# Optimization experiments

Hardware: AMD Instinct MI355X
Metric: run time of the kernel (lower is better)

## Reference

```python
"""Hybrid decoder trunk: interleaved MoBA block-sparse attention / Conformer convolution layers, each followed by a PEER product-key expert channel mixer.

Inputs: x (BATCH, SEQ, D_MODEL) float32 plus learned parameters (see setup_inputs).
Output: (BATCH, SEQ, D_MODEL).
Layer i uses mixer (i mod 2): 0 -> MoBA attention with a shared T5 relative-position bias, 1 -> Conformer convolution module.
Every layer: x += mixer(rmsnorm(x)); x += peer(rmsnorm(x)). Final rmsnorm.
"""
import math
import jax, jax.numpy as jnp
from jax import lax

D_MODEL = 1024
BATCH = 4
SEQ = 8192
DEPTH = 2

N_MIXERS = 2
N_HEADS = 16
HEAD_DIM = D_MODEL // N_HEADS
MOBA_BLOCK = 256
MOBA_TOPK = 3
Q_CHUNK = 64
REL_BUCKETS = 32
REL_MAX_DIST = 128
CONV_WIDTH = 31
PEER_HEADS = 8
PEER_NKEYS = 128
PEER_NEXPERTS = PEER_NKEYS * PEER_NKEYS
PEER_KEY_DIM = 256
PEER_HALF = PEER_KEY_DIM // 2
PEER_TOPK = 16
PEER_CHUNK = 128
EPS = 1e-6
NEG = -1e30


def rmsnorm(x, g):
    xf = x.astype(jnp.float32)
    y = xf * lax.rsqrt(jnp.mean(xf * xf, axis=-1, keepdims=True) + EPS)
    return (y * g.astype(jnp.float32)).astype(x.dtype)


def layernorm(x, g, b):
    xf = x.astype(jnp.float32)
    mu = jnp.mean(xf, axis=-1, keepdims=True)
    var = jnp.mean(jnp.square(xf - mu), axis=-1, keepdims=True)
    y = (xf - mu) * lax.rsqrt(var + EPS)
    return (y * g.astype(jnp.float32) + b.astype(jnp.float32)).astype(x.dtype)


def t5_bucket(dist):
    """dist = q_pos - k_pos (int32); causal T5 bucketing into REL_BUCKETS buckets."""
    max_exact = REL_BUCKETS // 2
    d = jnp.maximum(dist, 0)
    df = jnp.maximum(d, 1).astype(jnp.float32)
    large = max_exact + (jnp.log(df / max_exact) / math.log(REL_MAX_DIST / max_exact)
                         * (REL_BUCKETS - max_exact)).astype(jnp.int32)
    large = jnp.minimum(large, REL_BUCKETS - 1)
    return jnp.where(d < max_exact, d, large)


def moba_attention(h, w_qkv, w_o, rel_bias):
    B, S, D = h.shape
    qkv = h @ w_qkv
    q, k, v = jnp.split(qkv, 3, axis=-1)
    to_heads = lambda t: t.reshape(B, S, N_HEADS, HEAD_DIM).transpose(0, 2, 1, 3)
    q, k, v = to_heads(q), to_heads(k), to_heads(v)
    nb = -(-S // MOBA_BLOCK)
    pad = nb * MOBA_BLOCK - S
    k = jnp.pad(k, ((0, 0), (0, 0), (0, pad), (0, 0)))
    v = jnp.pad(v, ((0, 0), (0, 0), (0, pad), (0, 0)))
    k_blocks = k.reshape(B, N_HEADS, nb, MOBA_BLOCK, HEAD_DIM)
    v_blocks = v.reshape(B, N_HEADS, nb, MOBA_BLOCK, HEAD_DIM)
    k_mean = jnp.mean(k_blocks.astype(jnp.float32), axis=3).astype(k.dtype)
    n_sel = min(MOBA_TOPK, nb)
    scale = HEAD_DIM ** -0.5
    b_ix = jnp.arange(B)[:, None, None, None]
    h_ix = jnp.arange(N_HEADS)[:, None, None, None]
    blk_pos = jnp.arange(MOBA_BLOCK, dtype=jnp.int32)
    n_chunks = S // Q_CHUNK

    def chunk(c):
        q0 = c * Q_CHUNK
        own = q0 // MOBA_BLOCK
        qc = lax.dynamic_slice_in_dim(q, q0, Q_CHUNK, axis=2)
        q_pos = q0 + jnp.arange(Q_CHUNK, dtype=jnp.int32)
        gate = jnp.einsum('bhqd,bhnd->bhqn', qc, k_mean).astype(jnp.float32)
        past = jnp.arange(nb) < own
        gate = jnp.where(past, gate, NEG)
        _, sel = lax.top_k(gate, n_sel)
        sel_valid = sel < own
        k_sel = k_blocks[b_ix, jnp.arange(N_HEADS)[None, :, None, None], sel]
        v_sel = v_blocks[b_ix, jnp.arange(N_HEADS)[None, :, None, None], sel]
        s_sel = jnp.einsum('bhqd,bhqnkd->bhqnk', qc, k_sel).astype(jnp.float32) * scale
        k_pos_sel = sel[..., None] * MOBA_BLOCK + blk_pos
        bucket_sel = t5_bucket(q_pos[None, None, :, None, None] - k_pos_sel)
        bias_sel = rel_bias[h_ix[None], bucket_sel].astype(jnp.float32)
        s_sel = jnp.where(sel_valid[..., None], s_sel + bias_sel, NEG)
        k_own = lax.dynamic_slice_in_dim(k, own * MOBA_BLOCK, MOBA_BLOCK, axis=2)
        v_own = lax.dynamic_slice_in_dim(v, own * MOBA_BLOCK, MOBA_BLOCK, axis=2)
        s_own = jnp.einsum('bhqd,bhkd->bhqk', qc, k_own).astype(jnp.float32) * scale
        dist_own = q_pos[:, None] - (own * MOBA_BLOCK + blk_pos)[None, :]
        bias_own = rel_bias[:, t5_bucket(dist_own)].astype(jnp.float32)
        s_own = jnp.where(dist_own >= 0, s_own + bias_own[None], NEG)
        logits = jnp.concatenate([s_own, s_sel.reshape(B, N_HEADS, Q_CHUNK, n_sel * MOBA_BLOCK)], axis=-1)
        p = jax.nn.softmax(logits, axis=-1)
        p_own = p[..., :MOBA_BLOCK].astype(v.dtype)
        p_sel = p[..., MOBA_BLOCK:].reshape(B, N_HEADS, Q_CHUNK, n_sel, MOBA_BLOCK).astype(v.dtype)
        return (jnp.einsum('bhqk,bhkd->bhqd', p_own, v_own)
                + jnp.einsum('bhqnk,bhqnkd->bhqd', p_sel, v_sel))

    outs = lax.map(chunk, jnp.arange(n_chunks, dtype=jnp.int32))
    o = outs.transpose(1, 0, 3, 2, 4).reshape(B, S, D)
    return o @ w_o


def conformer_conv(h, w_pw1, b_pw1, w_dw, b_dw, ln_g, ln_b, w_pw2, b_pw2):
    a = h @ w_pw1 + b_pw1
    val, gate = jnp.split(a, 2, axis=-1)
    u = val * jax.nn.sigmoid(gate)
    u = lax.conv_general_dilated(u, w_dw[:, None, :], window_strides=(1,),
                                 padding=[(CONV_WIDTH - 1, 0)],
                                 dimension_numbers=('NWC', 'WIO', 'NWC'),
                                 feature_group_count=D_MODEL) + b_dw
    u = jax.nn.silu(layernorm(u, ln_g, ln_b))
    return u @ w_pw2 + b_pw2


def peer(h, w_pq, sub_keys, expert_u, expert_v):
    B, S, D = h.shape
    T = B * S
    xt = h.reshape(T, D)
    q = (xt @ w_pq).reshape(T, PEER_HEADS, 2, PEER_HALF)
    s = jnp.einsum('thcd,hcnd->thcn', q, sub_keys).astype(jnp.float32)
    top_s, top_i = lax.top_k(s, PEER_TOPK)
    cand_s = top_s[:, :, 0, :, None] + top_s[:, :, 1, None, :]
    cand_i = top_i[:, :, 0, :, None] * PEER_NKEYS + top_i[:, :, 1, None, :]
    best_s, best_pos = lax.top_k(cand_s.reshape(T, PEER_HEADS, PEER_TOPK * PEER_TOPK), PEER_TOPK)
    experts = jnp.take_along_axis(cand_i.reshape(T, PEER_HEADS, PEER_TOPK * PEER_TOPK), best_pos, axis=-1)
    gates = jax.nn.softmax(best_s, axis=-1)
    nc = T // PEER_CHUNK

    def chunk(args):
        xc, ec, gc = args
        u = expert_u[ec]
        act = jax.nn.gelu(jnp.einsum('cd,chkd->chk', xc, u))
        w = gc.astype(xc.dtype) * act
        return jnp.einsum('chk,chkd->cd', w, expert_v[ec])

    out = lax.map(chunk, (xt.reshape(nc, PEER_CHUNK, D),
                          experts.reshape(nc, PEER_CHUNK, PEER_HEADS, PEER_TOPK),
                          gates.reshape(nc, PEER_CHUNK, PEER_HEADS, PEER_TOPK)))
    return out.reshape(B, S, D)


def setup_inputs(seed: int = 0) -> dict:
    key = jax.random.key(seed)
    ks = jax.random.split(key, 24)
    n_attn = (DEPTH + 1) // 2
    n_conv = DEPTH // 2
    D = D_MODEL
    nrm = lambda k, shape, s: jax.random.normal(k, shape, jnp.float32) * s
    return {
        "x": nrm(ks[0], (BATCH, SEQ, D), 1.0),
        "rel_bias": nrm(ks[1], (N_HEADS, REL_BUCKETS), 0.2),
        "norm_mix": 1.0 + nrm(ks[2], (DEPTH, D), 0.05),
        "norm_ffn": 1.0 + nrm(ks[3], (DEPTH, D), 0.05),
        "attn_w_qkv": nrm(ks[4], (n_attn, D, 3 * D), D ** -0.5),
        "attn_w_o": nrm(ks[5], (n_attn, D, D), D ** -0.5),
        "conv_w_pw1": nrm(ks[6], (n_conv, D, 2 * D), D ** -0.5),
        "conv_b_pw1": nrm(ks[7], (n_conv, 2 * D), 0.01),
        "conv_w_dw": nrm(ks[8], (n_conv, CONV_WIDTH, D), CONV_WIDTH ** -0.5),
        "conv_b_dw": nrm(ks[9], (n_conv, D), 0.01),
        "conv_ln_g": 1.0 + nrm(ks[10], (n_conv, D), 0.05),
        "conv_ln_b": nrm(ks[11], (n_conv, D), 0.01),
        "conv_w_pw2": nrm(ks[12], (n_conv, D, D), D ** -0.5),
        "conv_b_pw2": nrm(ks[13], (n_conv, D), 0.01),
        "peer_w_q": nrm(ks[14], (DEPTH, D, PEER_HEADS * PEER_KEY_DIM), D ** -0.5),
        "peer_sub_keys": nrm(ks[15], (DEPTH, PEER_HEADS, 2, PEER_NKEYS, PEER_HALF), PEER_HALF ** -0.5),
        "peer_u": nrm(ks[16], (DEPTH, PEER_NEXPERTS, D), D ** -0.5),
        "peer_v": nrm(ks[17], (DEPTH, PEER_NEXPERTS, D), (PEER_HEADS * PEER_TOPK) ** -0.5),
        "norm_final": 1.0 + nrm(ks[18], (D,), 0.05),
    }


def reference(x, rel_bias, norm_mix, norm_ffn, attn_w_qkv, attn_w_o,
              conv_w_pw1, conv_b_pw1, conv_w_dw, conv_b_dw, conv_ln_g, conv_ln_b,
              conv_w_pw2, conv_b_pw2, peer_w_q, peer_sub_keys, peer_u, peer_v, norm_final):
    for i in range(DEPTH):
        h = rmsnorm(x, norm_mix[i])
        j = i // N_MIXERS
        if i % N_MIXERS == 0:
            mix = moba_attention(h, attn_w_qkv[j], attn_w_o[j], rel_bias)
        else:
            mix = conformer_conv(h, conv_w_pw1[j], conv_b_pw1[j], conv_w_dw[j], conv_b_dw[j],
                                 conv_ln_g[j], conv_ln_b[j], conv_w_pw2[j], conv_b_pw2[j])
        x = x + mix
        h = rmsnorm(x, norm_ffn[i])
        x = x + peer(h, peer_w_q[i], peer_sub_keys[i], peer_u[i], peer_v[i])
    return rmsnorm(x, norm_final)
```

## Files before the change

### kernel.hip

```cpp
#include <hip/hip_runtime.h>
#include <hip/hip_cooperative_groups.h>
#include <cstdio>
#include <cstdint>
namespace cg = cooperative_groups;

constexpr int BATCH = 4, SEQ = 8192, DM = 1024, NTOK = BATCH * SEQ;
constexpr int NHEAD = 16, HD = 64, MBLK = 256, NBLK = SEQ / MBLK;
constexpr int CONVW = 31;
constexpr int PH = 8, PNK = 128, PKD = 256, PHALF = 128, PTOPK = 16, NEXP = PNK * PNK;
constexpr float EPS = 1e-6f;
constexpr float LOG2E = 1.4426950408889634f;
constexpr float QSCALE = 0.125f * LOG2E;

constexpr int LDS_WTAB = 163328;
__device__ __forceinline__ int fresh_tid() {
    extern __shared__ __attribute__((aligned(16))) unsigned char lds_base_[];
    const unsigned hw = (unsigned)__builtin_amdgcn_s_getreg((5 << 11) | 4) & 63u;
    const int wv = __builtin_amdgcn_readfirstlane((int)*(volatile __attribute__((address_space(3))) unsigned*)((__attribute__((address_space(3))) unsigned char*)lds_base_ + LDS_WTAB + 4 * hw));
    int ln; asm volatile("v_mbcnt_lo_u32_b32 %0, -1, 0\n\tv_mbcnt_hi_u32_b32 %0, -1, %0" : "=v"(ln));
    int t = (wv << 6) | ln; asm volatile("" : "+v"(t)); return t; }
__device__ __forceinline__ int fresh_zero() { int z = 0; asm volatile("" : "+s"(z)); return z; }
namespace pg8 {
#define PG8_LAS __attribute__((address_space(3)))
typedef unsigned short bf16_t;
typedef short bf16x8 __attribute__((ext_vector_type(8)));
typedef float f32x4 __attribute__((ext_vector_type(4)));
typedef unsigned u32x4 __attribute__((ext_vector_type(4)));
constexpr int BM = 256, BK = 64, HALF = 128, HTB = HALF * BK * 2  , STAGE_BYTES = 8 * HTB, NXCD = 8, WGM = 8;

__host__ __device__ __forceinline__ int lds_byte(int r, int c) { const int st = (r >> 4) * 2 + (c >> 5), rr = r & 15, cc = c & 31, ob = rr * 64 + cc * 2; return st * 1024 + (ob ^ (((ob >> 9) & 1) << 5)); }
__host__ __device__ __forceinline__ void stage_rc(int b, int& R, int& C) { const int st = b / 1024, sb = b % 1024, swz = sb ^ (((sb >> 9) & 1) << 5); R = (st >> 1) * 16 + swz / 64; C = (st & 1) * 32 + (swz % 64) / 2; }
__host__ __device__ __forceinline__ int perm32(int rho) { const int n = rho >> 4, i = rho & 15; return 8 * (i >> 2) + 4 * n + (i & 3); }

struct Unit { int pm, pn; };
struct Gemm { const bf16_t* A; const bf16_t* Bt; int M, N, K; };

struct StaticOrder {
    int nM, nN, nwg, G, c;
    __host__ __device__ void init(int M, int N, int G_, int c_) { nM = M / BM; nN = N / BM; nwg = nM * nN; G = G_; c = c_; }
    __host__ __device__ bool next(int i, Unit& u) const {
        const long L = (long)i * G + c; if (L >= nwg) return false;
        int wgid = (int)L; { const int q = nwg / NXCD, r = nwg % NXCD, xcd = wgid % NXCD, off = wgid / NXCD; wgid = (xcd < r ? xcd * (q + 1) : r * (q + 1) + (xcd - r) * q) + off; }
        const int nig = WGM * nN, gid = wgid / nig, fm = gid * WGM, gsz = (nM - fm) < WGM ? (nM - fm) : WGM;
        u.pm = fm + ((wgid % nig) % gsz); u.pn = (wgid % nig) / gsz; return true;
    }
    __device__ __forceinline__ void a_ready(const Unit&) const {}
    __device__ __forceinline__ void done(const Unit&) const {}
};

__device__ __forceinline__ unsigned cvt_pk_bf16(float lo, float hi) { unsigned r; asm volatile("v_cvt_pk_bf16_f32 %0, %1, %2" : "=v"(r) : "v"(lo), "v"(hi)); return r; }
typedef unsigned u32x2 __attribute__((ext_vector_type(2)));
__device__ __forceinline__ void st16_wt(void* p, const u32x4 v) { asm volatile("global_store_dwordx4 %0, %1, off sc1\n\ts_nop 1" :: "v"(p), "v"(v) : "memory"); }
__device__ __forceinline__ u32x4 pack8(const f32x4 a, const f32x4 b) { u32x4 w; w.x = cvt_pk_bf16(a[0], a[1]); w.y = cvt_pk_bf16(a[2], a[3]); w.z = cvt_pk_bf16(b[0], b[1]); w.w = cvt_pk_bf16(b[2], b[3]); return w; }
__device__ __forceinline__ float slab_rinv(const float* slab, int row) {
    const f32x4* sp = (const f32x4*)(slab + (size_t)row * 16); const f32x4 a = sp[0], b = sp[1], c = sp[2], d = sp[3];
    const float s = ((a[0] + a[1]) + (a[2] + a[3])) + ((b[0] + b[1]) + (b[2] + b[3])) + ((c[0] + c[1]) + (c[2] + c[3])) + ((d[0] + d[1]) + (d[2] + d[3]));
// ... 20 lines not shown
};

struct EpiVT {
    static constexpr bool PERM = true, AFTER_DRAIN = false;
    bf16_t* VB; const float* rinv;
    __device__ __forceinline__ void operator()(const f32x4 (&acc)[2][2][4][2], const Unit& u, int wr, int wc, int fr, int fq) const {
        const int ch0 = u.pm * BM + wr * 64 + fr;
#pragma unroll
        for (int bj = 0; bj < 2; ++bj) { const int t0 = u.pn * BM + bj * HALF + wc * 32 + 8 * fq; const int b = t0 >> 13, s0 = t0 & 8191, g16 = s0 >> 4, hi8 = (s0 >> 3) & 1;
            const f32x4 r0 = *(const f32x4*)(rinv + t0), r1 = *(const f32x4*)(rinv + t0 + 4);
#pragma unroll
            for (int ai = 0; ai < 2; ++ai)
#pragma unroll
                for (int m = 0; m < 4; ++m) { const int ch = ch0 + ai * HALF + m * 16; const int head = ch >> 6, d = ch & 63;
                    bf16_t* base = VB + ((size_t)((b * 16 + head) * 512 + g16) * 1024 + d * 16);
                    const f32x4 v0 = acc[ai][bj][m][0] * r0, v1 = acc[ai][bj][m][1] * r1;
                    u32x2 w0, w1; w0.x = cvt_pk_bf16(v0[0], v0[1]); w0.y = cvt_pk_bf16(v0[2], v0[3]); w1.x = cvt_pk_bf16(v1[0], v1[1]); w1.y = cvt_pk_bf16(v1[2], v1[3]);
                    *(u32x2*)(base + (hi8 ? 4 : 0)) = w0; *(u32x2*)(base + (hi8 ? 12 : 8)) = w1; } }
    }
};

struct EpiRes {
    static constexpr bool PERM = true, AFTER_DRAIN = false;
    const bf16_t* resid; bf16_t* xb; unsigned* xq; float* xs; float* slab; const float* bias;
    __device__ __forceinline__ void operator()(const f32x4 (&acc)[2][2][4][2], const Unit& u, int wr, int wc, int fr, int fq) const {
        const int row0 = u.pm * BM + wr * 64 + fr;
#pragma unroll
        for (int ai = 0; ai < 2; ++ai)
#pragma unroll
            for (int m = 0; m < 4; ++m) { const int row = row0 + ai * HALF + m * 16; float ss = 0.f;
#pragma unroll
                for (int bj = 0; bj < 2; ++bj) { const int c0 = u.pn * BM + bj * HALF + wc * 32 + 8 * fq; const size_t off = (size_t)row * 1024 + c0;
                    const u32x4 rb = __builtin_nontemporal_load((const u32x4*)(resid + off));
                    f32x4 v0 = acc[ai][bj][m][0] + (f32x4){__uint_as_float(rb.x << 16), __uint_as_float(rb.x & 0xffff0000u), __uint_as_float(rb.y << 16), __uint_as_float(rb.y & 0xffff0000u)};
                    f32x4 v1 = acc[ai][bj][m][1] + (f32x4){__uint_as_float(rb.z << 16), __uint_as_float(rb.z & 0xffff0000u), __uint_as_float(rb.w << 16), __uint_as_float(rb.w & 0xffff0000u)};
                    if (bias) { v0 += *(const f32x4*)(bias + c0); v1 += *(const f32x4*)(bias + c0 + 4); }
                    *(u32x4*)(xb + off) = pack8(v0, v1);
                    {
                        float am = fmaxf(fmaxf(fmaxf(fabsf(v0[0]), fabsf(v0[1])), fmaxf(fabsf(v0[2]), fabsf(v0[3]))), fmaxf(fmaxf(fabsf(v1[0]), fabsf(v1[1])), fmaxf(fabsf(v1[2]), fabsf(v1[3]))));
                        am = fmaxf(am, __shfl_xor(am, 16)); am = fmaxf(am, __shfl_xor(am, 32));
                        const float inv = am > 0.f ? 119.0f / am : 0.f; unsigned hh = 0u, ll = 0u;
#pragma unroll
                        for (int i = 0; i < 8; ++i) { const int q8 = (int)rintf((i < 4 ? v0[i & 3] : v1[i & 3]) * inv); const int lo = ((q8 + 8) & 15) - 8; const int hi = (q8 - lo) >> 4;
                            hh |= ((unsigned)hi & 15u) << (4 * i); ll |= ((unsigned)lo & 15u) << (4 * i); }
                        u32x2 qq; qq.x = hh; qq.y = ll; *(u32x2*)(xq + ((size_t)row * 128 + (c0 >> 3)) * 2) = qq;
                        if (fq == 0) xs[(size_t)row * 32 + (c0 >> 5)] = am; }
                    ss += ((v0[0] * v0[0] + v0[1] * v0[1]) + (v0[2] * v0[2] + v0[3] * v0[3])) + ((v1[0] * v1[0] + v1[1] * v1[1]) + (v1[2] * v1[2] + v1[3] * v1[3])); }
                ss += __shfl_xor(ss, 16); ss += __shfl_xor(ss, 32);
                if (fq == 0) slab[(size_t)row * 16 + u.pn * 4 + wc] = ss; }
    }
};

struct EpiScale {
    static constexpr bool PERM = true, AFTER_DRAIN = false;
    bf16_t* O; int ldc; const float* slab; const float* rinv; bool nost = false;
    __device__ __forceinline__ void operator()(const f32x4 (&acc)[2][2][4][2], const Unit& u, int wr, int wc, int fr, int fq) const {
        const int row0 = u.pm * BM + wr * 64 + fr;
#pragma unroll
        for (int ai = 0; ai < 2; ++ai)
#pragma unroll
// ... 6 lines not shown
    }
};

struct EpiGlu {
    static constexpr bool PERM = true, AFTER_DRAIN = false;
    bf16_t* UG; const float* rinv; const float* bias;
    __device__ __forceinline__ void operator()(const f32x4 (&acc)[2][2][4][2], const Unit& u, int wr, int wc, int fr, int fq) const {
        const int row0 = u.pm * BM + wr * 64 + fr; const int cv = u.pn * HALF + wc * 32 + 8 * fq;
        f32x4 bv[2], bg[2];
#pragma unroll
        for (int n = 0; n < 2; ++n) { bv[n] = *(const f32x4*)(bias + cv + 4 * n); bg[n] = *(const f32x4*)(bias + 1024 + cv + 4 * n); }
#pragma unroll
        for (int ai = 0; ai < 2; ++ai)
#pragma unroll
            for (int m = 0; m < 4; ++m) { const int row = row0 + ai * HALF + m * 16; const float rs = slab_rinv(rinv, row); f32x4 o[2];
#pragma unroll
                for (int n = 0; n < 2; ++n) { const f32x4 a = acc[ai][0][m][n] * rs + bv[n], g = acc[ai][1][m][n] * rs + bg[n];
#pragma unroll
                    for (int i = 0; i < 4; ++i) o[n][i] = a[i] * __builtin_amdgcn_rcpf(1.0f + __builtin_amdgcn_exp2f(-1.4426950408889634f * g[i])); }
                *(u32x4*)(UG + (size_t)row * 1024 + cv) = pack8(o[0], o[1]); }
    }
};

template <class Epi, class Sched, bool ALIGN_EPI = false, bool SP2 = false>
__device__ __forceinline__ void gemm_phase(PG8_LAS unsigned char* lds, const Gemm g, const Sched& S, const Epi& E) {
    const int tid = fresh_tid(), wid = __builtin_amdgcn_readfirstlane(tid >> 6), lane = tid & 63, wr = wid >> 2, wc = wid & 3, fr = lane & 15, fq = lane >> 4;
    const int K = g.K, nt = K / BK;
    unsigned voffA[2], voffB[2];
#pragma unroll
    for (int i = 0; i < 2; ++i) { int R, C; stage_rc(tid * 16 + i * 8192, R, C); const int Rb = Epi::PERM ? ((R & ~31) + perm32(R & 31)) : R;
        voffA[i] = (unsigned)(R * K + C) * 2u; voffB[i] = (unsigned)(Rb * K + C) * 2u; }
    const size_t kstep = (size_t)(BK * 2);
    const size_t hstep = (size_t)HALF * K * 2;
    const size_t tstep = 2 * hstep;
    const unsigned ldsw = (unsigned)wid * 1024u;
    const int aoff = lds_byte(wr * 64 + fr, fq * 8), boff = lds_byte(wc * 32 + fr, fq * 8);
#define PG8_SA(b, h) (((b) * 2 + (h)) * HTB)
#define PG8_SB(b, h) ((4 + (b) * 2 + (h)) * HTB)
#define PG8_STAGE(bufoff, gbase, voff) do { _Pragma("unroll") for (int _i = 0; _i < 2; ++_i) \
        __builtin_amdgcn_global_load_lds((const unsigned*)((const char*)(gbase) + (voff)[_i]), (PG8_LAS unsigned*)(lds + (bufoff) + ldsw + _i * 8192), 16, 0, 0); } while (0)
#define PG8_LDA(dst, b, h) do { _Pragma("unroll") for (int m = 0; m < 4; ++m) _Pragma("unroll") for (int k = 0; k < 2; ++k) dst[m][k] = *(const PG8_LAS bf16x8*)(lds + PG8_SA(b, h) + aoff + m * 2048 + k * 1024); } while (0)
#define PG8_LDB(dst, b, h) do { _Pragma("unroll") for (int n = 0; n < 2; ++n) _Pragma("unroll") for (int k = 0; k < 2; ++k) dst[n][k] = *(const PG8_LAS bf16x8*)(lds + PG8_SB(b, h) + boff + n * 2048 + k * 1024); } while (0)
#define PG8_MMA(ai, bj, At, Bt) do { __builtin_amdgcn_s_setprio(1); _Pragma("unroll") for (int m = 0; m < 4; ++m) _Pragma("unroll") for (int n = 0; n < 2; ++n) _Pragma("unroll") for (int k = 0; k < 2; ++k) \
        acc[ai][bj][m][n] = __builtin_amdgcn_mfma_f32_16x16x32_bf16(Bt[n][k], At[m][k], acc[ai][bj][m][n], 0, 0, 0); __builtin_amdgcn_s_setprio(0); } while (0)
#define PG8_WAIT_V(n) asm volatile("s_waitcnt vmcnt(" #n ")" ::: "memory")
#define PG8_WAIT_L(n) asm volatile("s_waitcnt lgkmcnt(" #n ")" ::: "memory")
#define PG8_BAR __builtin_amdgcn_s_barrier()
#define PG8_SCHED __builtin_amdgcn_sched_barrier(0)
    Unit cur, nxt; int ui = 0;
    if (!S.next(0, cur)) return;
    f32x4 acc[2][2][4][2];
#pragma unroll
    for (int a = 0; a < 2; ++a)
#pragma unroll
        for (int b = 0; b < 2; ++b)
#pragma unroll
            for (int m = 0; m < 4; ++m)
#pragma unroll
                for (int n = 0; n < 2; ++n) acc[a][b][m][n] = (f32x4){0.f, 0.f, 0.f, 0.f};
    bf16x8 At[4][2], B0[2][2], B1[2][2];
    const char* cA = (const char*)g.A + (size_t)cur.pm * tstep; const char* cB = (const char*)g.Bt + (size_t)cur.pn * tstep;
    S.a_ready(cur);
    if constexpr (SP2) {
        PG8_STAGE(PG8_SB(0, 0), cB, voffB); PG8_STAGE(PG8_SB(0, 1), cB + hstep, voffB); PG8_STAGE(PG8_SA(0, 0), cA, voffA); PG8_STAGE(PG8_SA(0, 1), cA + hstep, voffA);
        if (wr == 1) PG8_BAR;
        PG8_WAIT_V(2); PG8_BAR;
        PG8_STAGE(PG8_SB(1, 0), cB + kstep, voffB); PG8_STAGE(PG8_SA(1, 0), cA + kstep, voffA); PG8_STAGE(PG8_SB(1, 1), cB + hstep + kstep, voffB);
        PG8_WAIT_V(6); PG8_BAR;
    } else {
        PG8_STAGE(PG8_SB(0, 0), cB, voffB); PG8_STAGE(PG8_SA(0, 0), cA, voffA); PG8_STAGE(PG8_SB(0, 1), cB + hstep, voffB); PG8_STAGE(PG8_SA(0, 1), cA + hstep, voffA);
        if (wr == 1) PG8_BAR;
        PG8_WAIT_V(4); PG8_BAR;
        PG8_STAGE(PG8_SB(1, 0), cB + kstep, voffB); PG8_STAGE(PG8_SA(1, 0), cA + kstep, voffA); PG8_STAGE(PG8_SB(1, 1), cB + hstep + kstep, voffB);
        PG8_WAIT_V(6); PG8_BAR;
    }
    for (;;) {
        const bool has_next = S.next(ui + 1, nxt);
        const char* nA = has_next ? (const char*)g.A + (size_t)nxt.pm * tstep : cA; const char* nB = has_next ? (const char*)g.Bt + (size_t)nxt.pn * tstep : cB;
        for (int t = 0; t < nt; t += 2) {
            const bool last = (t == nt - 2);
            const char* a1 = cA + (size_t)(t + 1) * kstep;
            const char* a2 = last ? nA : cA + (size_t)(t + 2) * kstep; const char* b2 = last ? nB : cB + (size_t)(t + 2) * kstep;
            const char* a3 = a2 + kstep; const char* b3 = b2 + kstep;
// ... 48 lines not shown
#undef PG8_SB
#undef PG8_STAGE
#undef PG8_LDA
#undef PG8_LDB
#undef PG8_MMA
#undef PG8_WAIT_V
#undef PG8_WAIT_L
#undef PG8_BAR
#undef PG8_SCHED
}
}

#define DUPMODE 0
#define DUPMASK 0
constexpr size_t MiB = 1u << 20;
constexpr size_t WS_WQK = 1 * MiB, WS_WV = 5 * MiB, WS_WO = 7 * MiB, WS_WPW1 = 9 * MiB, WS_WPW2 = 13 * MiB, WS_WPQ = 15 * MiB  , WS_SUBK = 23 * MiB  ;
constexpr size_t WS_KMEAN = 24 * MiB  , WS_KNMAX = 24 * MiB + 768 * 1024  , WS_RINV0 = 25 * MiB  , WS_RINV2 = 25 * MiB + 512 * 1024;
constexpr size_t WS_SLAB1 = 26 * MiB  , WS_SLAB3 = 28 * MiB, WS_SLAB2 = 30 * MiB  ;
constexpr size_t WS_CENSUS = 0  , WS_BAR = 4096  , WS_CTL_BYTES = 20480  ;
constexpr size_t WS_P8 = 32 * MiB  , WS_PSC = 96 * MiB  , WS_XQ = 64 * MiB  , WS_XS = 100 * MiB  ;
constexpr size_t WS_R0 = 160 * MiB  , WS_R1 = 224 * MiB  , WS_R2 = 288 * MiB  , WS_R3 = 352 * MiB  ;
constexpr size_t WS_WQ = 104 * MiB  , WS_WSC = 108 * MiB  ;
constexpr size_t WS_KMF = 110 * MiB  ;
constexpr size_t WS_EXP = 416 * MiB  , WS_GATE = 424 * MiB  , WS_S2 = 440 * MiB  , WS_END = 504 * MiB;

constexpr int NWAVES = 8, NTHREADS = NWAVES * 64;
constexpr int LDS_BYTES = 163840;

#define LAS __attribute__((address_space(3)))
typedef unsigned short bf16;
typedef unsigned v4u __attribute__((ext_vector_type(4)));
typedef unsigned v2u __attribute__((ext_vector_type(2)));
typedef float f32x4 __attribute__((ext_vector_type(4)));
typedef float f32x2 __attribute__((ext_vector_type(2)));
typedef float f32x16 __attribute__((ext_vector_type(16)));
typedef short bf16x8 __attribute__((ext_vector_type(8)));
typedef __bf16 bf16x2v __attribute__((ext_vector_type(2)));

__device__ __forceinline__ unsigned f2bf(float f) { unsigned u = __builtin_bit_cast(unsigned, f); return (u + 0x7fffu + ((u >> 16) & 1u)) >> 16; }
__device__ __forceinline__ unsigned pk2(float lo, float hi) { return f2bf(lo) | (f2bf(hi) << 16); }
__device__ __forceinline__ unsigned cvtpk(float lo, float hi) { f32x2 v = {lo, hi}; bf16x2v b = __builtin_convertvector(v, bf16x2v); return __builtin_bit_cast(unsigned, b); }
__device__ __forceinline__ float bflo(unsigned w) { return __uint_as_float(w << 16); }
__device__ __forceinline__ float bfhi(unsigned w) { return __uint_as_float(w & 0xffff0000u); }
__device__ __forceinline__ float dot2bf(unsigned a, unsigned b, float c) { return __builtin_amdgcn_fdot2_f32_bf16(__builtin_bit_cast(bf16x2v, a), __builtin_bit_cast(bf16x2v, b), c, false); }
template <int CTRL> __device__ __forceinline__ float dppf(float x) { return __builtin_bit_cast(float, __builtin_amdgcn_mov_dpp(__builtin_bit_cast(int, x), CTRL, 0xf, 0xf, true)); }
template <int CTRL> __device__ __forceinline__ int dppi(int x) { return __builtin_amdgcn_mov_dpp(x, CTRL, 0xf, 0xf, true); }
// ... 80 lines not shown
}

struct XcdInfo { int idx, nx, rank, nloc; };
constexpr int PSL = 4;
constexpr size_t WS_TBLQ = 19456;
constexpr int LDS_ATTQ = 163200;
constexpr size_t WS_ATTQ = 18432;
constexpr int LDS_XCC = 163824;
__device__ __forceinline__ XcdInfo xcd_info(const unsigned* census, const unsigned char* lds) {
    const int xcc = (int)*(const unsigned*)(lds + LDS_XCC); XcdInfo xi; xi.rank = (int)*(const unsigned*)(lds + LDS_XCC + 4); xi.idx = 0; xi.nx = 0; xi.nloc = 1;
    for (int j = 0; j < 16; ++j) { const int cj = (int)census[j]; if (cj > 0) { xi.nx++; if (j < xcc) xi.idx++; } if (j == xcc && cj > 0) xi.nloc = cj; }
    return xi;
}

__device__ __forceinline__ void p0_transpose_item(const float* W, int ldw, int K, int N, const float* gain, bf16* WT, int mode, LAS float* scr, int item, int lane) {
    const int nblk = N / 32, kb = item / nblk, nb = item % nblk, k0 = 64 * kb, n0 = 32 * nb;
#pragma unroll 8
    for (int i = 0; i < 32; ++i) { const int kk = 2 * i + (lane >> 5); const float g = gain ? gain[k0 + kk] : 1.0f; scr[kk * 33 + (lane & 31)] = W[(size_t)(k0 + kk) * ldw + n0 + (lane & 31)] * g; }
    asm volatile("s_waitcnt lgkmcnt(0)" ::: "memory");
    const int c = lane & 7;
#pragma unroll
    for (int j = 0; j < 4; ++j) { const int n = (lane >> 3) + 8 * j; const LAS float* s = scr + (8 * c) * 33 + n;
        v4u o; o.x = pk2(s[0 * 33], s[1 * 33]); o.y = pk2(s[2 * 33], s[3 * 33]); o.z = pk2(s[4 * 33], s[5 * 33]); o.w = pk2(s[6 * 33], s[7 * 33]);
        const int nn = n0 + n; const int drow = (mode == 0) ? nn : ((nn < 1024) ? ((nn >> 7) * 256 + (nn & 127)) : ((((nn - 1024) >> 7) * 256) + 128 + (nn & 127)));
        *(v4u*)(WT + (size_t)drow * K + k0 + 8 * c) = o; }
    asm volatile("s_waitcnt lgkmcnt(0)" ::: "memory");
}

__device__ __forceinline__ void p0_prologue(const Args& A, LAS unsigned char* lds, int gw, int NGW, int wave, int lane) {
    unsigned char* ws = A.ws;
    LAS float* scr = (LAS float*)(lds + wave * 16384);
    constexpr int I_QK = 16 * 64, I_V = 16 * 32, I_O = 16 * 32, I_P1 = 16 * 64, I_P2 = 16 * 32, I_PQ = 16 * 64;
    constexpr int NITEMS = I_QK + I_V + I_O + I_P1 + I_P2 + 2 * I_PQ;
    for (int it = gw; it < NITEMS; it += NGW) {
        int r = it;
        if (r < I_QK) { p0_transpose_item(A.w_qkv, 3072, 1024, 2048, A.norm_mix, (bf16*)(ws + WS_WQK), 0, scr, r, lane); continue; } r -= I_QK;
        if (r < I_V) { p0_transpose_item(A.w_qkv + 2048, 3072, 1024, 1024, A.norm_mix, (bf16*)(ws + WS_WV), 0, scr, r, lane); continue; } r -= I_V;
        if (r < I_O) { p0_transpose_item(A.w_o, 1024, 1024, 1024, nullptr, (bf16*)(ws + WS_WO), 0, scr, r, lane); continue; } r -= I_O;
        if (r < I_P1) { p0_transpose_item(A.w_pw1, 2048, 1024, 2048, A.norm_mix + 1024, (bf16*)(ws + WS_WPW1), 1, scr, r, lane); continue; } r -= I_P1;
        if (r < I_P2) { p0_transpose_item(A.w_pw2, 1024, 1024, 1024, nullptr, (bf16*)(ws + WS_WPW2), 0, scr, r, lane); continue; } r -= I_P2;
        if (r < I_PQ) { p0_transpose_item(A.w_pq, 2048, 1024, 2048, A.norm_ffn, (bf16*)(ws + WS_WPQ), 0, scr, r, lane); continue; } r -= I_PQ;
        p0_transpose_item(A.w_pq + (size_t)1024 * 2048, 2048, 1024, 2048, A.norm_ffn + 1024, (bf16*)(ws + WS_WPQ + 4 * MiB), 0, scr, r, lane);
    }
    for (int m0 = gw; m0 < NTOK; m0 += 2 * NGW) {
        f32x4 v[2][4]; int ms[2]; ms[0] = m0; ms[1] = (m0 + NGW < NTOK) ? m0 + NGW : m0;
#pragma unroll
        for (int q = 0; q < 2; ++q) { const f32x4* xr = (const f32x4*)(A.x + (size_t)ms[q] * DM) + lane;
#pragma unroll
            for (int j = 0; j < 4; ++j) v[q][j] = xr[64 * j]; }
#pragma unroll
        for (int q = 0; q < 2; ++q) { const int m = ms[q]; float s = 0.f;
#pragma unroll
            for (int j = 0; j < 4; ++j) s += (v[q][j].x * v[q][j].x + v[q][j].y * v[q][j].y) + (v[q][j].z * v[q][j].z + v[q][j].w * v[q][j].w);
            s = wave_sum(s);
            if (lane == 0) ((float*)(ws + WS_RINV0))[m] = 1.0f / sqrtf(s * (1.0f / DM) + EPS);
            v2u* o8 = (v2u*)((bf16*)(ws + WS_R0) + (size_t)m * DM) + lane;
#pragma unroll
            for (int j = 0; j < 4; ++j) { v2u w; w.x = pk2(v[q][j].x, v[q][j].y); w.y = pk2(v[q][j].z, v[q][j].w); o8[64 * j] = w; } }
    }
    const size_t gt = (size_t)gw * 64 + lane, NGT = (size_t)NGW * 64;
    for (size_t i = gt; i < (size_t)2 * PH * 2 * PNK * PHALF / 8; i += NGT) {
        const f32x4 a = *(const f32x4*)(A.sub_keys + i * 8), b = *(const f32x4*)(A.sub_keys + i * 8 + 4);
        v4u o; o.x = pk2(a.x, a.y); o.y = pk2(a.z, a.w); o.z = pk2(b.x, b.y); o.w = pk2(b.z, b.w);
        *(v4u*)((bf16*)(ws + WS_SUBK) + i * 8) = o;
    }
// ... 200 lines not shown
#pragma unroll
        for (int o = 1; o < 32; o <<= 1) { const int v = __shfl_up(pre, o); if ((lane & 31) >= o) pre += v; }
        const int tot = __shfl(pre, 31); const int start = pre - n;
        if (lane < 32) for (int k = 0; k < n; ++k) items[start + k] = ((unsigned)lane << 16) | (unsigned)(32 * k);
        if (lane >= 32 && lane < 40) items[tot + (lane - 32)] = (0xffu << 16) | (unsigned)(7 - (lane - 32));
        if (lane == 0) { cnt[32] = (unsigned)(tot + 8); cnt[33] = 0u; }
    }
    __syncthreads();
    }
    const int nitems = (int)cnt[32];
#if (DUPMASK >> 20) & 1
    for (;;) {
        int it = 0; if (lane == 0) it = (int)atomicAdd(&cnt[33], 1u); it = __builtin_amdgcn_readfirstlane(it);
        if (it >= nitems) break;
        attn_item<DUPMODE>(lds, QH, KB, VB, bh, own, items[it], lane);
    }
    __syncthreads();
    if (tid == 0) cnt[33] = 0u;
    __syncthreads();
#endif
    for (;;) {
        int it = 0; if (lane == 0) it = (int)atomicAdd(&cnt[33], 1u); it = __builtin_amdgcn_readfirstlane(it);
        if (it >= nitems) break;
        attn_item<0>(lds, QH, KB, VB, bh, own, items[it], lane);
    }
    __syncthreads();
    { const int row = tid >> 1, half = tid & 1; const int nsl = 1 + (own < 3 ? own : 3);
      float acc[32]; float l = 0.f;
#pragma unroll
      for (int i = 0; i < 32; ++i) acc[i] = 0.f;
      for (int s = 0; s < nsl; ++s) { l += lsl[row * 4 + s]; const v4u* src = (const v4u*)(lds + AT_OS + row * AT_RS + s * 128 + 64 * half);
#pragma unroll
          for (int c = 0; c < 4; ++c) { const v4u w = src[c]; acc[8 * c] += bflo(w.x); acc[8 * c + 1] += bfhi(w.x); acc[8 * c + 2] += bflo(w.y); acc[8 * c + 3] += bfhi(w.y); acc[8 * c + 4] += bflo(w.z); acc[8 * c + 5] += bfhi(w.z); acc[8 * c + 6] += bflo(w.w); acc[8 * c + 7] += bfhi(w.w); } }
      const float inv = 1.0f / l;
      bf16* dst = O + ((size_t)(b * 8192 + own * 256 + row)) * 1024 + h * 64 + 32 * half;
#pragma unroll
      for (int c = 0; c < 4; ++c) { v4u w; w.x = cvtpk(acc[8 * c] * inv, acc[8 * c + 1] * inv); w.y = cvtpk(acc[8 * c + 2] * inv, acc[8 * c + 3] * inv); w.z = cvtpk(acc[8 * c + 4] * inv, acc[8 * c + 5] * inv); w.w = cvtpk(acc[8 * c + 6] * inv, acc[8 * c + 7] * inv);
          *(v4u*)(dst + 8 * c) = w; } }
    __syncthreads();
}

__device__ __forceinline__ int ord_key(float x) { const int u = __float_as_int(x); return u ^ ((u >> 31) & 0x7fffffff); }
__device__ __forceinline__ float ord_val(int k) { return __int_as_float(k ^ ((k >> 31) & 0x7fffffff)); }
__device__ __forceinline__ int sel_i(bool c, int a, int b) { asm volatile("" : "+v"(a), "+v"(b)); return c ? a : b; }
__device__ __forceinline__ float sel_f(bool c, float a, float b) { asm volatile("" : "+v"(a), "+v"(b)); return c ? a : b; }
__device__ __forceinline__ int imax(int a, int b) { return a > b ? a : b; }
__device__ __forceinline__ int imin(int a, int b) { return a < b ? a : b; }
// ... 425 lines not shown
    REP(1) { PH_BEGIN pg8::Gemm g{(const bf16*)(ws + WS_WV), (bf16*)(ws + WS_R0), 1024, NTOK, 1024}; pg8::StaticOrder S; S.init(1024, NTOK, G, bx);
      pg8::EpiVT E{(bf16*)(ws + WS_R3), (const float*)(ws + WS_RINV0)};
      pg8::gemm_phase<pg8::EpiVT, pg8::StaticOrder, true, true>(lds3, g, S, E); }
    GRID_BAR();
    REP(2) { PH_BEGIN for (int it = gw; it < BATCH * NHEAD * NBLK; it += NGW) kstats_item((const bf16*)(ws + WS_R2), (float*)(ws + WS_KMEAN), (bf16*)(ws + WS_KMF), (float*)(ws + WS_KNMAX), it, lane); }
    GRID_BAR();
    if (PHASE_HI < 2) return;
    REP(3) { PH_BEGIN const XcdInfo xi = xcd_info((const unsigned*)(ws + WS_CENSUS), lds);
      const int nbh = (64 - xi.idx + xi.nx - 1) / xi.nx;
      unsigned* ctr = (unsigned*)(ws + WS_ATTQ) + 16 * xi.idx;
      if (xi.rank < TBL_WGS) {
        for (;;) {
          if (tid == 0) *(volatile unsigned*)(lds + LDS_ATTQ) = __hip_atomic_fetch_add((unsigned*)(ws + WS_TBLQ), 1u, __ATOMIC_RELAXED, __HIP_MEMORY_SCOPE_AGENT);
          __syncthreads();
          const int ch = (int)*(volatile unsigned*)(lds + LDS_ATTQ);
          __syncthreads();
          if (ch >= 4 * NEXP / 64) break;
          convert_table_rows(A, ws, ch * 64 + wave * 8, lane);
        }
      }
      for (;;) {
        if (tid == 0) *(volatile unsigned*)(lds + LDS_ATTQ) = __hip_atomic_fetch_add(ctr, 1u, __ATOMIC_RELAXED, __HIP_MEMORY_SCOPE_AGENT);
        __syncthreads();
        const int q = (int)*(volatile unsigned*)(lds + LDS_ATTQ);
        if (q >= nbh * 32) break;
        const int sidx = q >> 5, pos = q & 31; const int bh = xi.idx + sidx * xi.nx; const int own = 31 - pos;
        attn_unit(A, ws, lds, bh >> 4, bh & 15, own, tid, wave, lane);
      } }
    GRID_BAR();
    if (PHASE_HI < 3) return;
    REP(4) { PH_BEGIN pg8::Gemm g{(bf16*)(ws + WS_S2), (const bf16*)(ws + WS_WO), NTOK, 1024, 1024}; pg8::StaticOrder S; S.init(NTOK, 1024, G, bx);
      pg8::EpiRes E{(const bf16*)(ws + WS_R0), (bf16*)(ws + WS_R1), (unsigned*)(ws + WS_XQ), (float*)(ws + WS_XS), (float*)(ws + WS_SLAB1), nullptr};
      pg8::gemm_phase<pg8::EpiRes, pg8::StaticOrder, true, true>(lds3, g, S, E); }
    GRID_BAR();
    if (PHASE_HI < 4) return;
#pragma unroll 1
    for (int layer = 0; layer < 2; ++layer) {
        REP(5) { PH_BEGIN pg8::Gemm g{(bf16*)(ws + WS_R1), (const bf16*)(ws + WS_WPQ + (size_t)layer * 4 * MiB), NTOK, 2048, 1024}; pg8::StaticOrder S; S.init(NTOK, 2048, G, bx);
          pg8::EpiScale E{(bf16*)(ws + WS_R2), 2048, nullptr, nullptr, (DUPMODE == 3) && rep_ == 0};
          pg8::gemm_phase<pg8::EpiScale, pg8::StaticOrder, true, true>(lds3, g, S, E); }
        GRID_BAR();
        if (PHASE_HI < 5) return;
        REP(6) { PH_BEGIN const int h = bx & 7;
          topk_stage_keys(lds, (const bf16*)(ws + WS_SUBK) + (size_t)layer * (PH * 2 * PNK * PHALF) + (size_t)h * (2 * PNK * PHALF), tid);
          __syncthreads();
          for (int tt = bx >> 3; tt < NTOK / 256; tt += G >> 3) topk_wave(lds, (const bf16*)(ws + WS_R2), (const float*)(ws + (layer == 0 ? WS_SLAB1 : WS_SLAB3)), (unsigned short*)(ws + WS_EXP), (float*)(ws + WS_GATE), tt * 256 + wave * 32, h, wave, lane);
          __syncthreads(); }
        GRID_BAR();
        if (PHASE_HI < 6) return;
        REP(7) { PH_BEGIN const XcdInfo xi = xcd_info((const unsigned*)(ws + WS_CENSUS), lds);
          peer_u_pass(ws + WS_P8 + (size_t)(layer * 2 + 0) * PSL * NEXP * 128, (const unsigned short*)(ws + WS_EXP), (const unsigned*)(ws + WS_XQ), (const float*)(ws + WS_XS), (bf16*)(ws + WS_R2), xi, wave, lane); }
        GRID_BAR();
        REP(8) { PH_BEGIN peer_w_pass((const bf16*)(ws + WS_R2), (const unsigned short*)(ws + WS_EXP), (const float*)(ws + WS_GATE), (unsigned*)(ws + WS_WQ), (float*)(ws + WS_WSC), (const float*)(ws + (layer == 0 ? WS_SLAB1 : WS_SLAB3)),
                               (const float*)(ws + WS_PSC) + (layer * 2 + 0) * NEXP, (const float*)(ws + WS_PSC) + (layer * 2 + 1) * NEXP, gw, NGW, lane); }
        GRID_BAR();
#if (DUPMASK >> 23) & 1
        for (int k_ = 0; k_ < 10; ++k_) GRID_BAR();
#endif
        REP(9) { PH_BEGIN const XcdInfo xi = xcd_info((const unsigned*)(ws + WS_CENSUS), lds);
          const unsigned char* V8 = ws + WS_P8 + (size_t)(layer * 2 + 1) * PSL * NEXP * 128;
          if (DUPMODE >= 12 && DUPMODE <= 13) probe_gather<(DUPMODE >= 12 && DUPMODE <= 13) ? DUPMODE - 10 : 2>(V8, (const unsigned short*)(ws + WS_EXP), (float*)(ws + WS_END), xi, wave, lane);
          if (DUPMODE == 1 || DUPMODE == 2) peer_v_pass<DUPMODE>(V8, (const unsigned short*)(ws + WS_EXP), (const unsigned*)(ws + WS_WQ), (const float*)(ws + WS_WSC), (const bf16*)(ws + WS_R1), (bf16*)(ws + WS_S2), (float*)(ws + WS_SLAB2), xi, wave, lane);
          peer_v_pass<0>(V8, (const unsigned short*)(ws + WS_EXP), (const unsigned*)(ws + WS_WQ), (const float*)(ws + WS_WSC), (const bf16*)(ws + WS_R1), (bf16*)(ws + WS_S2), (float*)(ws + WS_SLAB2), xi, wave, lane); }
        if (layer == 1) { GRID_BAR(); REP(13) { PH_BEGIN final_norm_pass((const bf16*)(ws + WS_S2), A.out, (const float*)(ws + WS_SLAB2), A.norm_final, gw, NGW, lane); } }
        if (layer == 1) break;
        GRID_BAR();
        if (PHASE_HI < 7) return;
        REP(10) { PH_BEGIN pg8::Gemm g{(bf16*)(ws + WS_S2), (const bf16*)(ws + WS_WPW1), NTOK, 2048, 1024}; pg8::StaticOrder S; S.init(NTOK, 2048, G, bx);
          pg8::EpiGlu E{(bf16*)(ws + WS_R1), (const float*)(ws + WS_SLAB2), A.b_pw1};
          pg8::gemm_phase<pg8::EpiGlu, pg8::StaticOrder, true, true>(lds3, g, S, E); }
        GRID_BAR();
        if (PHASE_HI < 8) return;
        REP(11) { PH_BEGIN conv_phase(lds, (const bf16*)(ws + WS_R1), (bf16*)(ws + WS_R0), A.w_dw, A.b_dw, A.ln_g, A.ln_b, bx, G, wave, lane); }
        GRID_BAR();
        if (PHASE_HI < 9) return;
        REP(12) { PH_BEGIN pg8::Gemm g{(bf16*)(ws + WS_R0), (const bf16*)(ws + WS_WPW2), NTOK, 1024, 1024}; pg8::StaticOrder S; S.init(NTOK, 1024, G, bx);
          pg8::EpiRes E{(const bf16*)(ws + WS_S2), (bf16*)(ws + WS_R1), (unsigned*)(ws + WS_XQ), (float*)(ws + WS_XS), (float*)(ws + WS_SLAB3), A.b_pw2};
          pg8::gemm_phase<pg8::EpiRes, pg8::StaticOrder, true, true>(lds3, g, S, E); }
        GRID_BAR();
    }
#undef PH_BEGIN
}

extern "C" void kernel_launch(void* const* d_in, const int* in_sizes, int n_in, void* d_out, int out_size, void* d_ws, size_t ws_size, hipStream_t stream) {
    static int grid = 0;
    if (grid == 0) {
        if (n_in != 19 || in_sizes[0] != NTOK * DM || out_size != NTOK * DM || ws_size < WS_END) { fprintf(stderr, "kernel_launch: unexpected shapes (n_in %d, in0 %d, out %d, ws %zu)\n", n_in, n_in > 0 ? in_sizes[0] : -1, out_size, ws_size); grid = -1; return; }
        int dev = 0, cus = 0, per_cu = 0;
        if (hipGetDevice(&dev) != hipSuccess || hipDeviceGetAttribute(&cus, hipDeviceAttributeMultiprocessorCount, dev) != hipSuccess) { grid = -1; return; }
        if (hipFuncSetAttribute((const void*)fwd_megakernel, hipFuncAttributeMaxDynamicSharedMemorySize, LDS_BYTES) != hipSuccess) { fprintf(stderr, "kernel_launch: hipFuncSetAttribute failed\n"); grid = -1; return; }
        if (hipOccupancyMaxActiveBlocksPerMultiprocessor(&per_cu, (const void*)fwd_megakernel, NTHREADS, LDS_BYTES) != hipSuccess || per_cu < 1) { fprintf(stderr, "kernel_launch: occupancy query failed (%d)\n", per_cu); (void)hipGetLastError(); grid = -1; return; }
        grid = cus;
        if (grid % 8 != 0) grid -= grid % 8;
    }
    if (grid < 0) return;
    Args a{};
    a.x = (const float*)d_in[0]; a.rel_bias = (const float*)d_in[1]; a.norm_mix = (const float*)d_in[2]; a.norm_ffn = (const float*)d_in[3]; a.w_qkv = (const float*)d_in[4]; a.w_o = (const float*)d_in[5];
    a.w_pw1 = (const float*)d_in[6]; a.b_pw1 = (const float*)d_in[7]; a.w_dw = (const float*)d_in[8]; a.b_dw = (const float*)d_in[9]; a.ln_g = (const float*)d_in[10]; a.ln_b = (const float*)d_in[11];
    a.w_pw2 = (const float*)d_in[12]; a.b_pw2 = (const float*)d_in[13]; a.w_pq = (const float*)d_in[14]; a.sub_keys = (const float*)d_in[15]; a.peer_u = (const float*)d_in[16]; a.peer_v = (const float*)d_in[17];
    a.norm_final = (const float*)d_in[18]; a.out = (float*)d_out; a.ws = (unsigned char*)d_ws;
// ... 6 lines not shown
```

Measured before the change: 2.201 ms.

## Run PEER query projection GEMM in FP8 with scaled MFMA

The residual epilogue now also writes an FP8 (e4m3, scaled by 4) copy of the activations, and the PEER query weights are pre-transposed into FP8 scaled by 64. The PEER query GEMM then reads these FP8 operands and uses the 16x16x128 scaled f8f6f4 MFMA with a fixed exponent scale that undoes the pre-scaling. This halves operand bytes and doubles MFMA throughput per instruction for that GEMM. It adds an extra FP8 store in the epilogue and risks accuracy loss from FP8 quantization and clamping. Two work-item indices are also made wave-uniform via readfirstlane.

```diff
diff --git a/kernel.hip b/kernel.hip
--- a/kernel.hip
+++ b/kernel.hip
@@ -32,6 +32,8 @@
 __host__ __device__ __forceinline__ void stage_rc(int b, int& R, int& C) { const int st = b / 1024, sb = b % 1024, swz = sb ^ (((sb >> 9) & 1) << 5); R = (st >> 1) * 16 + swz / 64; C = (st & 1) * 32 + (swz % 64) / 2; }
 __host__ __device__ __forceinline__ int perm32(int rho) { const int n = rho >> 4, i = rho & 15; return 8 * (i >> 2) + 4 * n + (i & 3); }
 
+typedef int v8i_t __attribute__((ext_vector_type(8))); typedef int v4i_t __attribute__((ext_vector_type(4)));
+__device__ __forceinline__ v8i_t cat8(bf16x8 lo, bf16x8 hi) { const v4i_t a = __builtin_bit_cast(v4i_t, lo), b = __builtin_bit_cast(v4i_t, hi); return __builtin_shufflevector(a, b, 0, 1, 2, 3, 4, 5, 6, 7); }
 struct Unit { int pm, pn; };
 struct Gemm { const bf16_t* A; const bf16_t* Bt; int M, N, K; };
 
@@ -98,7 +100,7 @@
 
 struct EpiRes {
     static constexpr bool PERM = true, AFTER_DRAIN = false;
-    const bf16_t* resid; bf16_t* xb; unsigned* xq; float* xs; float* slab; const float* bias;
+    const bf16_t* resid; bf16_t* xb; unsigned* xq; float* xs; float* slab; const float* bias; unsigned char* x8;
     __device__ __forceinline__ void operator()(const f32x4 (&acc)[2][2][4][2], const Unit& u, int wr, int wc, int fr, int fq) const {
         const int row0 = u.pm * BM + wr * 64 + fr;
 #pragma unroll
@@ -112,6 +114,10 @@
                     f32x4 v1 = acc[ai][bj][m][1] + (f32x4){__uint_as_float(rb.z << 16), __uint_as_float(rb.z & 0xffff0000u), __uint_as_float(rb.w << 16), __uint_as_float(rb.w & 0xffff0000u)};
                     if (bias) { v0 += *(const f32x4*)(bias + c0); v1 += *(const f32x4*)(bias + c0 + 4); }
                     *(u32x4*)(xb + off) = pack8(v0, v1);
+                    { const f32x4 s0 = __builtin_elementwise_min(__builtin_elementwise_max(v0 * 4.0f, (f32x4){-448.f, -448.f, -448.f, -448.f}), (f32x4){448.f, 448.f, 448.f, 448.f}), s1 = __builtin_elementwise_min(__builtin_elementwise_max(v1 * 4.0f, (f32x4){-448.f, -448.f, -448.f, -448.f}), (f32x4){448.f, 448.f, 448.f, 448.f});
+                      int p0 = __builtin_amdgcn_cvt_pk_fp8_f32(s0[0], s0[1], 0, false); p0 = __builtin_amdgcn_cvt_pk_fp8_f32(s0[2], s0[3], p0, true);
+                      int p1 = __builtin_amdgcn_cvt_pk_fp8_f32(s1[0], s1[1], 0, false); p1 = __builtin_amdgcn_cvt_pk_fp8_f32(s1[2], s1[3], p1, true);
+                      u32x2 pp; pp.x = (unsigned)p0; pp.y = (unsigned)p1; *(u32x2*)(x8 + off) = pp; }
                     {
                         float am = fmaxf(fmaxf(fmaxf(fabsf(v0[0]), fabsf(v0[1])), fmaxf(fabsf(v0[2]), fabsf(v0[3]))), fmaxf(fmaxf(fabsf(v1[0]), fabsf(v1[1])), fmaxf(fabsf(v1[2]), fabsf(v1[3]))));
                         am = fmaxf(am, __shfl_xor(am, 16)); am = fmaxf(am, __shfl_xor(am, 32));
@@ -164,7 +170,7 @@
     }
 };
 
-template <class Epi, class Sched, bool ALIGN_EPI = false, bool SP2 = false>
+template <class Epi, class Sched, bool ALIGN_EPI = false, bool SP2 = false, bool F8 = false>
 __device__ __forceinline__ void gemm_phase(PG8_LAS unsigned char* lds, const Gemm g, const Sched& S, const Epi& E) {
     const int tid = fresh_tid(), wid = __builtin_amdgcn_readfirstlane(tid >> 6), lane = tid & 63, wr = wid >> 2, wc = wid & 3, fr = lane & 15, fq = lane >> 4;
     const int K = g.K, nt = K / BK;
@@ -181,10 +187,16 @@
 #define PG8_SB(b, h) ((4 + (b) * 2 + (h)) * HTB)
 #define PG8_STAGE(bufoff, gbase, voff) do { _Pragma("unroll") for (int _i = 0; _i < 2; ++_i) \
         __builtin_amdgcn_global_load_lds((const unsigned*)((const char*)(gbase) + (voff)[_i]), (PG8_LAS unsigned*)(lds + (bufoff) + ldsw + _i * 8192), 16, 0, 0); } while (0)
-#define PG8_LDA(dst, b, h) do { _Pragma("unroll") for (int m = 0; m < 4; ++m) _Pragma("unroll") for (int k = 0; k < 2; ++k) dst[m][k] = *(const PG8_LAS bf16x8*)(lds + PG8_SA(b, h) + aoff + m * 2048 + k * 1024); } while (0)
-#define PG8_LDB(dst, b, h) do { _Pragma("unroll") for (int n = 0; n < 2; ++n) _Pragma("unroll") for (int k = 0; k < 2; ++k) dst[n][k] = *(const PG8_LAS bf16x8*)(lds + PG8_SB(b, h) + boff + n * 2048 + k * 1024); } while (0)
-#define PG8_MMA(ai, bj, At, Bt) do { __builtin_amdgcn_s_setprio(1); _Pragma("unroll") for (int m = 0; m < 4; ++m) _Pragma("unroll") for (int n = 0; n < 2; ++n) _Pragma("unroll") for (int k = 0; k < 2; ++k) \
-        acc[ai][bj][m][n] = __builtin_amdgcn_mfma_f32_16x16x32_bf16(Bt[n][k], At[m][k], acc[ai][bj][m][n], 0, 0, 0); __builtin_amdgcn_s_setprio(0); } while (0)
+#define PG8_LDA(dst, b, h) do { if constexpr (F8) { _Pragma("unroll") for (int m = 0; m < 4; ++m) dst##8[m] = cat8(*(const PG8_LAS bf16x8*)(lds + PG8_SA(b, h) + aoff + m * 2048), *(const PG8_LAS bf16x8*)(lds + PG8_SA(b, h) + aoff + m * 2048 + 1024)); } \
+    else { _Pragma("unroll") for (int m = 0; m < 4; ++m) _Pragma("unroll") for (int k = 0; k < 2; ++k) dst[m][k] = *(const PG8_LAS bf16x8*)(lds + PG8_SA(b, h) + aoff + m * 2048 + k * 1024); } } while (0)
+#define PG8_LDB(dst, b, h) do { if constexpr (F8) { _Pragma("unroll") for (int n = 0; n < 2; ++n) dst##8[n] = cat8(*(const PG8_LAS bf16x8*)(lds + PG8_SB(b, h) + boff + n * 2048), *(const PG8_LAS bf16x8*)(lds + PG8_SB(b, h) + boff + n * 2048 + 1024)); } \
+    else { _Pragma("unroll") for (int n = 0; n < 2; ++n) _Pragma("unroll") for (int k = 0; k < 2; ++k) dst[n][k] = *(const PG8_LAS bf16x8*)(lds + PG8_SB(b, h) + boff + n * 2048 + k * 1024); } } while (0)
+#define PG8_MMA(ai, bj, At, Bt) do { __builtin_amdgcn_s_setprio(1); \
+    if constexpr (F8) { _Pragma("unroll") for (int m = 0; m < 4; ++m) _Pragma("unroll") for (int n = 0; n < 2; ++n) \
+        asm volatile("v_mfma_scale_f32_16x16x128_f8f6f4 %0, %1, %2, %0, %3, %3 op_sel_hi:[0,0,0]" : "+v"(acc[ai][bj][m][n]) : "v"(Bt##8[n]), "v"(At##8[m]), "v"(gsc)); }     \
+    else { _Pragma("unroll") for (int m = 0; m < 4; ++m) _Pragma("unroll") for (int n = 0; n < 2; ++n) _Pragma("unroll") for (int k = 0; k < 2; ++k) \
+        acc[ai][bj][m][n] = __builtin_amdgcn_mfma_f32_16x16x32_bf16(Bt[n][k], At[m][k], acc[ai][bj][m][n], 0, 0, 0); } \
+    __builtin_amdgcn_s_setprio(0); } while (0)
 #define PG8_WAIT_V(n) asm volatile("s_waitcnt vmcnt(" #n ")" ::: "memory")
 #define PG8_WAIT_L(n) asm volatile("s_waitcnt lgkmcnt(" #n ")" ::: "memory")
 #define PG8_BAR __builtin_amdgcn_s_barrier()
@@ -200,7 +212,7 @@
             for (int m = 0; m < 4; ++m)
 #pragma unroll
                 for (int n = 0; n < 2; ++n) acc[a][b][m][n] = (f32x4){0.f, 0.f, 0.f, 0.f};
-    bf16x8 At[4][2], B0[2][2], B1[2][2];
+    bf16x8 At[4][2], B0[2][2], B1[2][2]; v8i_t At8[4], B08[2], B18[2]; const int gsc = 0x7B7B7B7B;
     const char* cA = (const char*)g.A + (size_t)cur.pm * tstep; const char* cB = (const char*)g.Bt + (size_t)cur.pn * tstep;
     S.a_ready(cur);
     if constexpr (SP2) {
@@ -295,6 +307,7 @@
 constexpr size_t WS_R0 = 160 * MiB  , WS_R1 = 224 * MiB  , WS_R2 = 288 * MiB  , WS_R3 = 352 * MiB  ;
 constexpr size_t WS_WQ = 104 * MiB  , WS_WSC = 108 * MiB  ;
 constexpr size_t WS_KMF = 110 * MiB  ;
+constexpr size_t WS_X8 = 114 * MiB  ;
 constexpr size_t WS_EXP = 416 * MiB  , WS_GATE = 424 * MiB  , WS_S2 = 440 * MiB  , WS_END = 504 * MiB;
 
 constexpr int NWAVES = 8, NTHREADS = NWAVES * 64;
@@ -421,8 +434,14 @@
 #pragma unroll
     for (int j = 0; j < 4; ++j) { const int n = (lane >> 3) + 8 * j; const LAS float* s = scr + (8 * c) * 33 + n;
         v4u o; o.x = pk2(s[0 * 33], s[1 * 33]); o.y = pk2(s[2 * 33], s[3 * 33]); o.z = pk2(s[4 * 33], s[5 * 33]); o.w = pk2(s[6 * 33], s[7 * 33]);
-        const int nn = n0 + n; const int drow = (mode == 0) ? nn : ((nn < 1024) ? ((nn >> 7) * 256 + (nn & 127)) : ((((nn - 1024) >> 7) * 256) + 128 + (nn & 127)));
-        *(v4u*)(WT + (size_t)drow * K + k0 + 8 * c) = o; }
+        const int nn = n0 + n; const int drow = (mode != 1) ? nn : ((nn < 1024) ? ((nn >> 7) * 256 + (nn & 127)) : ((((nn - 1024) >> 7) * 256) + 128 + (nn & 127)));
+        if (mode == 2) { float f[8];
+#pragma unroll
+            for (int i = 0; i < 8; ++i) f[i] = fminf(fmaxf(s[i * 33] * 64.0f, -448.f), 448.f);
+            int p0 = __builtin_amdgcn_cvt_pk_fp8_f32(f[0], f[1], 0, false); p0 = __builtin_amdgcn_cvt_pk_fp8_f32(f[2], f[3], p0, true);
+            int p1 = __builtin_amdgcn_cvt_pk_fp8_f32(f[4], f[5], 0, false); p1 = __builtin_amdgcn_cvt_pk_fp8_f32(f[6], f[7], p1, true);
+            *(v2u*)((unsigned char*)WT + (size_t)drow * K + k0 + 8 * c) = (v2u){(unsigned)p0, (unsigned)p1}; }
+        else *(v4u*)(WT + (size_t)drow * K + k0 + 8 * c) = o; }
     asm volatile("s_waitcnt lgkmcnt(0)" ::: "memory");
 }
 
@@ -438,8 +457,8 @@
         if (r < I_O) { p0_transpose_item(A.w_o, 1024, 1024, 1024, nullptr, (bf16*)(ws + WS_WO), 0, scr, r, lane); continue; } r -= I_O;
         if (r < I_P1) { p0_transpose_item(A.w_pw1, 2048, 1024, 2048, A.norm_mix + 1024, (bf16*)(ws + WS_WPW1), 1, scr, r, lane); continue; } r -= I_P1;
         if (r < I_P2) { p0_transpose_item(A.w_pw2, 1024, 1024, 1024, nullptr, (bf16*)(ws + WS_WPW2), 0, scr, r, lane); continue; } r -= I_P2;
-        if (r < I_PQ) { p0_transpose_item(A.w_pq, 2048, 1024, 2048, A.norm_ffn, (bf16*)(ws + WS_WPQ), 0, scr, r, lane); continue; } r -= I_PQ;
-        p0_transpose_item(A.w_pq + (size_t)1024 * 2048, 2048, 1024, 2048, A.norm_ffn + 1024, (bf16*)(ws + WS_WPQ + 4 * MiB), 0, scr, r, lane);
+        if (r < I_PQ) { p0_transpose_item(A.w_pq, 2048, 1024, 2048, A.norm_ffn, (bf16*)(ws + WS_WPQ), 2, scr, r, lane); continue; } r -= I_PQ;
+        p0_transpose_item(A.w_pq + (size_t)1024 * 2048, 2048, 1024, 2048, A.norm_ffn + 1024, (bf16*)(ws + WS_WPQ + 4 * MiB), 2, scr, r, lane);
     }
     for (int m0 = gw; m0 < NTOK; m0 += 2 * NGW) {
         f32x4 v[2][4]; int ms[2]; ms[0] = m0; ms[1] = (m0 + NGW < NTOK) ? m0 + NGW : m0;
@@ -686,7 +705,7 @@
     for (;;) {
         int it = 0; if (lane == 0) it = (int)atomicAdd(&cnt[33], 1u); it = __builtin_amdgcn_readfirstlane(it);
         if (it >= nitems) break;
-        attn_item<0>(lds, QH, KB, VB, bh, own, items[it], lane);
+        attn_item<0>(lds, QH, KB, VB, bh, own, (unsigned)__builtin_amdgcn_readfirstlane((int)items[it]), lane);
     }
     __syncthreads();
     { const int row = tid >> 1, half = tid & 1; const int nsl = 1 + (own < 3 ? own : 3);
@@ -1158,7 +1177,7 @@
       for (;;) {
         if (tid == 0) *(volatile unsigned*)(lds + LDS_ATTQ) = __hip_atomic_fetch_add(ctr, 1u, __ATOMIC_RELAXED, __HIP_MEMORY_SCOPE_AGENT);
         __syncthreads();
-        const int q = (int)*(volatile unsigned*)(lds + LDS_ATTQ);
+        const int q = __builtin_amdgcn_readfirstlane((int)*(volatile unsigned*)(lds + LDS_ATTQ));
         if (q >= nbh * 32) break;
         const int sidx = q >> 5, pos = q & 31; const int bh = xi.idx + sidx * xi.nx; const int own = 31 - pos;
         attn_unit(A, ws, lds, bh >> 4, bh & 15, own, tid, wave, lane);
@@ -1166,15 +1185,15 @@
     GRID_BAR();
     if (PHASE_HI < 3) return;
     REP(4) { PH_BEGIN pg8::Gemm g{(bf16*)(ws + WS_S2), (const bf16*)(ws + WS_WO), NTOK, 1024, 1024}; pg8::StaticOrder S; S.init(NTOK, 1024, G, bx);
-      pg8::EpiRes E{(const bf16*)(ws + WS_R0), (bf16*)(ws + WS_R1), (unsigned*)(ws + WS_XQ), (float*)(ws + WS_XS), (float*)(ws + WS_SLAB1), nullptr};
+      pg8::EpiRes E{(const bf16*)(ws + WS_R0), (bf16*)(ws + WS_R1), (unsigned*)(ws + WS_XQ), (float*)(ws + WS_XS), (float*)(ws + WS_SLAB1), nullptr, ws + WS_X8};
       pg8::gemm_phase<pg8::EpiRes, pg8::StaticOrder, true, true>(lds3, g, S, E); }
     GRID_BAR();
     if (PHASE_HI < 4) return;
 #pragma unroll 1
     for (int layer = 0; layer < 2; ++layer) {
-        REP(5) { PH_BEGIN pg8::Gemm g{(bf16*)(ws + WS_R1), (const bf16*)(ws + WS_WPQ + (size_t)layer * 4 * MiB), NTOK, 2048, 1024}; pg8::StaticOrder S; S.init(NTOK, 2048, G, bx);
+        REP(5) { PH_BEGIN pg8::Gemm g{(bf16*)(ws + WS_X8), (const bf16*)(ws + WS_WPQ + (size_t)layer * 4 * MiB), NTOK, 2048, 512};      pg8::StaticOrder S; S.init(NTOK, 2048, G, bx);
           pg8::EpiScale E{(bf16*)(ws + WS_R2), 2048, nullptr, nullptr, (DUPMODE == 3) && rep_ == 0};
-          pg8::gemm_phase<pg8::EpiScale, pg8::StaticOrder, true, true>(lds3, g, S, E); }
+          pg8::gemm_phase<pg8::EpiScale, pg8::StaticOrder, true, true, true>(lds3, g, S, E); }
         GRID_BAR();
         if (PHASE_HI < 5) return;
         REP(6) { PH_BEGIN const int h = bx & 7;
@@ -1211,7 +1230,7 @@
         GRID_BAR();
         if (PHASE_HI < 9) return;
         REP(12) { PH_BEGIN pg8::Gemm g{(bf16*)(ws + WS_R0), (const bf16*)(ws + WS_WPW2), NTOK, 1024, 1024}; pg8::StaticOrder S; S.init(NTOK, 1024, G, bx);
-          pg8::EpiRes E{(const bf16*)(ws + WS_S2), (bf16*)(ws + WS_R1), (unsigned*)(ws + WS_XQ), (float*)(ws + WS_XS), (float*)(ws + WS_SLAB3), A.b_pw2};
+          pg8::EpiRes E{(const bf16*)(ws + WS_S2), (bf16*)(ws + WS_R1), (unsigned*)(ws + WS_XQ), (float*)(ws + WS_XS), (float*)(ws + WS_SLAB3), A.b_pw2, ws + WS_X8};
           pg8::gemm_phase<pg8::EpiRes, pg8::StaticOrder, true, true>(lds3, g, S, E); }
         GRID_BAR();
     }
```

Result: faster. 2.135 ms (-3.0%).
